# Optimization experiments

Measured on AMD Instinct MI355X. Metric: run time of the kernel, lower is better.

## Reference

```python
"""Hybrid chunk-causal streaming-encoder trunk (YOCO-style dual path).

Layers 0..N_A_LAYERS-1: pre-RMSNorm S5 diagonal state-space mixer (64 groups of 16
channels, each driving a 64-dim complex-diagonal MIMO state, ZOH discretised,
associative scan over positions, Re(C s) + D u, GELU, GLU), then a SwiGLU FFN.
After the last S5 layer (including its FFN) one shared K/V is computed: RMSNorm,
then a single projection to [K1 | K2 | V] with partial rotary on K1/K2.
Layers N_A_LAYERS..DEPTH-1: pre-RMSNorm differential attention (own queries Q1/Q2,
learned lambda, per-head RMSNorm, (1 - lambda_init) scale, output projection)
reading the shared K/V under the block-causal chunk mask, then a SwiGLU FFN.
Final RMSNorm.

Input  x: (BATCH, SEQ, D_MODEL) float32.  Output: (BATCH, SEQ, D_MODEL).
"""
import math
import jax, jax.numpy as jnp
from jax import lax

D_MODEL = 1024
BATCH = 1
SEQ = 16384
DEPTH = 2

CHUNK = 64
N_A_LAYERS = DEPTH // 2
N_B_LAYERS = DEPTH - N_A_LAYERS
SSM_GROUP = 16
N_GROUPS = D_MODEL // SSM_GROUP
SSM_STATE = 64
DT_MIN = 1e-3
DT_MAX = 1e-1
N_HEADS = 8
HEAD_DIM = 64
V_DIM = 2 * HEAD_DIM
ROT_DIM = HEAD_DIM // 4
ROPE_THETA = 500000.0
Q_BLOCK = 128
LAMBDA_INIT_STD = 0.1
FFN_HIDDEN = ((8 * D_MODEL + 3 * 256 - 1) // (3 * 256)) * 256
EPS = 1e-6


def rmsnorm(x, g):
    xf = x.astype(jnp.float32)
    xf = xf * lax.rsqrt(jnp.mean(xf * xf, axis=-1, keepdims=True) + EPS)
    return (xf * g.astype(jnp.float32)).astype(x.dtype)


def apply_partial_rope(x, pos):
    half = ROT_DIM // 2
    inv_freq = ROPE_THETA ** (-jnp.arange(half, dtype=jnp.float32) * 2.0 / ROT_DIM)
    ang = pos.astype(jnp.float32)[:, None] * inv_freq[None, :]
    cos = jnp.cos(ang)[None, :, None, :]
    sin = jnp.sin(ang)[None, :, None, :]
    xf = x.astype(jnp.float32)
    x1 = xf[..., :half]
    x2 = xf[..., half:ROT_DIM]
    rest = xf[..., ROT_DIM:]
    return jnp.concatenate([x1 * cos - x2 * sin, x2 * cos + x1 * sin, rest], axis=-1)


def swiglu(hn, w1, w3, w2):
    return (jax.nn.silu(hn @ w1) * (hn @ w3)) @ w2


def _cdiag_combine(e1, e2):
    a1r, a1i, b1r, b1i = e1
    a2r, a2i, b2r, b2i = e2
    return (a2r * a1r - a2i * a1i,
            a2r * a1i + a2i * a1r,
            a2r * b1r - a2i * b1i + b2r,
            a2r * b1i + a2i * b1r + b2i)


def s5_mixer(u, lam_re, lam_im, log_dt, b_re, b_im, c_re, c_im, d_skip, w_glu):
    f32 = jnp.float32
    bsz, L, _ = u.shape
    uf = u.astype(f32)
    lr, li = lam_re.astype(f32), lam_im.astype(f32)
    dt = jnp.exp(log_dt.astype(f32))[:, None]
    mag = jnp.exp(lr * dt)
    abar_re, abar_im = mag * jnp.cos(li * dt), mag * jnp.sin(li * dt)
    nr, ni = abar_re - 1.0, abar_im
    den = lr * lr + li * li
    fr = (nr * lr + ni * li) / den
    fi = (ni * lr - nr * li) / den
    br, bi = b_re.astype(f32), b_im.astype(f32)
    bb_re = fr[..., None] * br - fi[..., None] * bi
    bb_im = fr[..., None] * bi + fi[..., None] * br
    ug = uf.reshape(bsz, L, N_GROUPS, SSM_GROUP)
    bu_re = jnp.einsum('blgc,gpc->blgp', ug, bb_re)
    bu_im = jnp.einsum('blgc,gpc->blgp', ug, bb_im)
    a_re = jnp.broadcast_to(abar_re, bu_re.shape)
    a_im = jnp.broadcast_to(abar_im, bu_im.shape)
    _, _, s_re, s_im = lax.associative_scan(_cdiag_combine, (a_re, a_im, bu_re, bu_im), axis=1)
    y = (jnp.einsum('blgp,gcp->blgc', s_re, c_re.astype(f32))
         - jnp.einsum('blgp,gcp->blgc', s_im, c_im.astype(f32)))
    y = y.reshape(bsz, L, D_MODEL) + d_skip.astype(f32) * uf
    z = jax.nn.gelu(y)
    za, zb = jnp.split(z @ w_glu.astype(f32), 2, axis=-1)
    return (za * jax.nn.sigmoid(zb)).astype(u.dtype)


def shared_kv(h, kv_norm_g, w_kv, pos):
    bsz, L, _ = h.shape
    kv = rmsnorm(h, kv_norm_g) @ w_kv
    hk = N_HEADS * HEAD_DIM
    k1 = kv[..., :hk].reshape(bsz, L, N_HEADS, HEAD_DIM)
    k2 = kv[..., hk:2 * hk].reshape(bsz, L, N_HEADS, HEAD_DIM)
    v = kv[..., 2 * hk:].reshape(bsz, L, N_HEADS, V_DIM).astype(jnp.float32)
    return apply_partial_rope(k1, pos), apply_partial_rope(k2, pos), v


def diff_attention(hn, k1, k2, v, w_q, lq1, lk1, lq2, lk2, subln_g, w_o, lam_init, pos):
    f32 = jnp.float32
    bsz, L, _ = hn.shape
    hq = N_HEADS * HEAD_DIM
    q = hn @ w_q
    q1 = apply_partial_rope(q[..., :hq].reshape(bsz, L, N_HEADS, HEAD_DIM), pos)
    q2 = apply_partial_rope(q[..., hq:].reshape(bsz, L, N_HEADS, HEAD_DIM), pos)
    lam = (jnp.exp(jnp.sum(lq1.astype(f32) * lk1.astype(f32)))
           - jnp.exp(jnp.sum(lq2.astype(f32) * lk2.astype(f32))) + lam_init)
    nblk = L // Q_BLOCK
    q1b = q1.reshape(bsz, nblk, Q_BLOCK, N_HEADS, HEAD_DIM).transpose(1, 0, 2, 3, 4)
    q2b = q2.reshape(bsz, nblk, Q_BLOCK, N_HEADS, HEAD_DIM).transpose(1, 0, 2, 3, 4)
    qpos = pos.reshape(nblk, Q_BLOCK)
    k_chunk = pos // CHUNK
    scale = HEAD_DIM ** -0.5

    def block(args):
        q1c, q2c, qp = args
        mask = (k_chunk[None, :] <= (qp // CHUNK)[:, None])[None, None]
        s1 = jnp.einsum('bqhd,bkhd->bhqk', q1c, k1) * scale
        s2 = jnp.einsum('bqhd,bkhd->bhqk', q2c, k2) * scale
        p1 = jax.nn.softmax(jnp.where(mask, s1, -jnp.inf), axis=-1)
        p2 = jax.nn.softmax(jnp.where(mask, s2, -jnp.inf), axis=-1)
        return jnp.einsum('bhqk,bkhe->bqhe', p1 - lam * p2, v)

    o = lax.map(block, (q1b, q2b, qpos))
    o = o.transpose(1, 0, 2, 3, 4).reshape(bsz, L, N_HEADS, V_DIM)
    o = rmsnorm(o, subln_g) * (1.0 - lam_init)
    return o.reshape(bsz, L, N_HEADS * V_DIM).astype(hn.dtype) @ w_o


def setup_inputs(seed: int = 0) -> dict:
    key = jax.random.key(seed)
    ks = jax.random.split(key, 32)
    f32 = jnp.float32
    D, F, G, P, C = D_MODEL, FFN_HIDDEN, N_GROUPS, SSM_STATE, SSM_GROUP
    nrm = lambda k, shape, s: jax.random.normal(k, shape, f32) * s
    x = jax.random.normal(ks[0], (BATCH, SEQ, D), f32)
    norm_mix_g = 1.0 + nrm(ks[1], (DEPTH, D), 0.02)
    norm_ffn_g = 1.0 + nrm(ks[2], (DEPTH, D), 0.02)
    ffn_w1 = nrm(ks[3], (DEPTH, D, F), D ** -0.5)
    ffn_w3 = nrm(ks[4], (DEPTH, D, F), D ** -0.5)
    ffn_w2 = nrm(ks[5], (DEPTH, F, D), F ** -0.5)
    ssm_lam_re = -0.5 + nrm(ks[6], (N_A_LAYERS, G, P), 0.01)
    ssm_lam_im = math.pi * jnp.arange(P, dtype=f32)[None, None, :] + nrm(ks[7], (N_A_LAYERS, G, P), 0.01)
    ssm_log_dt = jax.random.uniform(ks[8], (N_A_LAYERS, G), f32, math.log(DT_MIN), math.log(DT_MAX))
    ssm_b_re = nrm(ks[9], (N_A_LAYERS, G, P, C), (0.5 / C) ** 0.5)
    ssm_b_im = nrm(ks[10], (N_A_LAYERS, G, P, C), (0.5 / C) ** 0.5)
    ssm_c_re = nrm(ks[11], (N_A_LAYERS, G, C, P), (0.5 / P) ** 0.5)
    ssm_c_im = nrm(ks[12], (N_A_LAYERS, G, C, P), (0.5 / P) ** 0.5)
    ssm_d = nrm(ks[13], (N_A_LAYERS, D), 1.0)
    ssm_w_glu = nrm(ks[14], (N_A_LAYERS, D, 2 * D), D ** -0.5)
    kv_norm_g = 1.0 + nrm(ks[15], (D,), 0.02)
    w_kv = nrm(ks[16], (D, 2 * N_HEADS * HEAD_DIM + N_HEADS * V_DIM), D ** -0.5)
    attn_w_q = nrm(ks[17], (N_B_LAYERS, D, 2 * N_HEADS * HEAD_DIM), D ** -0.5)
    attn_lq1 = nrm(ks[18], (N_B_LAYERS, HEAD_DIM), LAMBDA_INIT_STD)
    attn_lk1 = nrm(ks[19], (N_B_LAYERS, HEAD_DIM), LAMBDA_INIT_STD)
    attn_lq2 = nrm(ks[20], (N_B_LAYERS, HEAD_DIM), LAMBDA_INIT_STD)
    attn_lk2 = nrm(ks[21], (N_B_LAYERS, HEAD_DIM), LAMBDA_INIT_STD)
    attn_subln_g = 1.0 + nrm(ks[22], (N_B_LAYERS, V_DIM), 0.02)
    attn_w_o = nrm(ks[23], (N_B_LAYERS, N_HEADS * V_DIM, D), (N_HEADS * V_DIM) ** -0.5)
    final_norm_g = 1.0 + nrm(ks[24], (D,), 0.02)
    return {"x": x, "norm_mix_g": norm_mix_g, "norm_ffn_g": norm_ffn_g,
            "ffn_w1": ffn_w1, "ffn_w3": ffn_w3, "ffn_w2": ffn_w2,
            "ssm_lam_re": ssm_lam_re, "ssm_lam_im": ssm_lam_im, "ssm_log_dt": ssm_log_dt,
            "ssm_b_re": ssm_b_re, "ssm_b_im": ssm_b_im, "ssm_c_re": ssm_c_re, "ssm_c_im": ssm_c_im,
            "ssm_d": ssm_d, "ssm_w_glu": ssm_w_glu, "kv_norm_g": kv_norm_g, "w_kv": w_kv,
            "attn_w_q": attn_w_q, "attn_lq1": attn_lq1, "attn_lk1": attn_lk1,
            "attn_lq2": attn_lq2, "attn_lk2": attn_lk2, "attn_subln_g": attn_subln_g,
            "attn_w_o": attn_w_o, "final_norm_g": final_norm_g}


def reference(x, norm_mix_g, norm_ffn_g, ffn_w1, ffn_w3, ffn_w2,
              ssm_lam_re, ssm_lam_im, ssm_log_dt, ssm_b_re, ssm_b_im, ssm_c_re, ssm_c_im,
              ssm_d, ssm_w_glu, kv_norm_g, w_kv,
              attn_w_q, attn_lq1, attn_lk1, attn_lq2, attn_lk2, attn_subln_g, attn_w_o,
              final_norm_g):
    L = x.shape[1]
    pos = jnp.arange(L, dtype=jnp.int32)
    h = x
    k1 = k2 = v = None
    for l in range(DEPTH):
        hn = rmsnorm(h, norm_mix_g[l])
        if l < N_A_LAYERS:
            h = h + s5_mixer(hn, ssm_lam_re[l], ssm_lam_im[l], ssm_log_dt[l],
                             ssm_b_re[l], ssm_b_im[l], ssm_c_re[l], ssm_c_im[l],
                             ssm_d[l], ssm_w_glu[l])
        else:
            if l == N_A_LAYERS:
                k1, k2, v = shared_kv(h, kv_norm_g, w_kv, pos)
            j = l - N_A_LAYERS
            lam_init = 0.8 - 0.6 * math.exp(-0.3 * l)
            h = h + diff_attention(hn, k1, k2, v, attn_w_q[j], attn_lq1[j], attn_lk1[j],
                                   attn_lq2[j], attn_lk2[j], attn_subln_g[j], attn_w_o[j],
                                   lam_init, pos)
        h = h + swiglu(rmsnorm(h, norm_ffn_g[l]), ffn_w1[l], ffn_w3[l], ffn_w2[l])
    return rmsnorm(h, final_norm_g)
```

## Files before the change

kernel.hip:

```cpp
#include <hip/hip_runtime.h>
#include <hip/hip_cooperative_groups.h>
#include <stdint.h>
#include <string.h>
#include <stdio.h>
namespace cg = cooperative_groups;

typedef unsigned short bf16_t;
typedef short bf16x8 __attribute__((ext_vector_type(8)));
typedef float f32x16 __attribute__((ext_vector_type(16)));
typedef float f32x4 __attribute__((ext_vector_type(4)));
typedef float f32x2 __attribute__((ext_vector_type(2)));
typedef unsigned u32x4 __attribute__((ext_vector_type(4)));
typedef unsigned u32x2 __attribute__((ext_vector_type(2)));

#define L_SEQ 16384
#define DM 1024
#define FFN 2816
#define NTHREADS 512
#ifndef REP_ATTN
#define REP_ATTN 1
#endif
#ifndef REP_UP
#define REP_UP 1
#endif
// ... 35 lines not shown
static constexpr size_t OFF_SPREV = OFF_B + 44 * MiB;
static constexpr size_t OFF_HB = OFF_B;
static constexpr size_t OFF_ON = OFF_B + 32 * MiB;

struct WJob { const float* src; bf16_t* dst; const float* gain; int K; int N; int ldsrc; int col0; int mode; int rowoff; float scale; int tile0; int ntn; int pad; };

struct Params {
    const float *x, *norm_mix_g, *norm_ffn_g, *ffn_w1, *ffn_w3, *ffn_w2;
    const float *lam_re, *lam_im, *log_dt, *b_re, *b_im, *c_re, *c_im, *ssm_d, *w_glu;
    const float *kv_norm_g, *w_kv, *w_q, *lq1, *lk1, *lq2, *lk2, *subln_g, *w_o, *final_g;
    float* out;
    char* ws;
    WJob jobs[12];
    int njobs; int ntiles_w;
};

__device__ __forceinline__ int get_tid(int wave_s) { int t = wave_s * 64 + (int)__builtin_amdgcn_mbcnt_hi(~0u, __builtin_amdgcn_mbcnt_lo(~0u, 0u)); asm volatile("" : "+v"(t)); return t; }
__device__ __forceinline__ unsigned pk_bf16(float lo, float hi) { unsigned r; asm("v_cvt_pk_bf16_f32 %0, %1, %2" : "=v"(r) : "v"(lo), "v"(hi)); return r; }
__device__ __forceinline__ float bf_lo(unsigned u) { return __uint_as_float(u << 16); }
__device__ __forceinline__ float bf_hi(unsigned u) { return __uint_as_float(u & 0xffff0000u); }
__device__ __forceinline__ float fast_rcp(float x) { return __builtin_amdgcn_rcpf(x); }
__device__ __forceinline__ float fast_exp2(float x) { return __builtin_amdgcn_exp2f(x); }
__device__ __forceinline__ float sigmoidf_(float x) { return fast_rcp(1.0f + fast_exp2(-1.4426950408889634f * x)); }
__device__ __forceinline__ float gelu_tanh(float x) {
    const float u = 0.7978845608028654f * x * (1.0f + 0.044715f * x * x);
    return x * fast_rcp(1.0f + fast_exp2(-2.8853900817779268f * u));
}

struct Seg { const bf16_t* W; long wrs; long wkhi; const bf16_t* X; long xrs; long xkhi; };

struct TileCtx { int wn, wm, lane; };

template <class Epi>
__device__ __forceinline__ void gemm_tile(const int wave_s, char* lds, const Seg s0, const int nk0_, const Seg s1, const int nk1_, Epi& epi) {
    int tid = get_tid(wave_s);
    const int lane = tid & 63;
    const int wn = wave_s >> 2, wm = wave_s & 3;
    const int lr = lane & 31, h = lane >> 5;
    const int nk0 = nk0_ * 2, nk1 = nk1_ * 2, nk = nk0 + nk1;
    const int cch = (lane & 3) ^ ((lane >> 4) & 3);
    const int row0 = wave_s * 32 + (lane >> 2);
    f32x16 acc[4][2];
#pragma unroll
    for (int a = 0; a < 4; ++a)
#pragma unroll
        for (int b = 0; b < 2; ++b)
#pragma unroll
            for (int r = 0; r < 16; ++r) acc[a][b][r] = 0.f;
    auto issue = [&](int t) {
        const bool first = t < nk0;
        const bf16_t* W = first ? s0.W : s1.W; const bf16_t* X = first ? s0.X : s1.X;
        const long wrs = first ? s0.wrs : s1.wrs, xrs = first ? s0.xrs : s1.xrs;
        const long wkhi = first ? s0.wkhi : s1.wkhi, xkhi = first ? s0.xkhi : s1.xkhi;
        const int kt = first ? t : t - nk0;
        const long kc = kt * 2 + (cch >> 1);
        const bf16_t* wp = W + (long)row0 * wrs + kc * wkhi + (cch & 1) * 8;
        const bf16_t* xp = X + (long)row0 * xrs + kc * xkhi + (cch & 1) * 8;
        char* st = lds + (t & 3) * 32768 + wave_s * 2048;
        __builtin_amdgcn_global_load_lds((const unsigned*)wp, (__attribute__((address_space(3))) unsigned*)(st), 16, 0, 0);
        __builtin_amdgcn_global_load_lds((const unsigned*)(wp + 16 * wrs), (__attribute__((address_space(3))) unsigned*)(st + 1024), 16, 0, 0);
        __builtin_amdgcn_global_load_lds((const unsigned*)xp, (__attribute__((address_space(3))) unsigned*)(st + 16384), 16, 0, 0);
        __builtin_amdgcn_global_load_lds((const unsigned*)(xp + 16 * xrs), (__attribute__((address_space(3))) unsigned*)(st + 16384 + 1024), 16, 0, 0);
    };
    const int sw = (lr >> 2) & 3;
    const int aoff = (wn * 128 + lr) * 64, boff = 16384 + (wm * 64 + lr) * 64;
    const int ch0 = ((0 + h) ^ sw) << 4, ch1 = ((2 + h) ^ sw) << 4;
    bf16x8 a0[4], b0[2], a1[4], b1[2];
    epi.pre(wm, lane, wn);
    issue(0); issue(1); issue(2); issue(3);
    asm volatile("s_waitcnt vmcnt(12)" ::: "memory");
    __builtin_amdgcn_s_barrier(); asm volatile("" ::: "memory");
#pragma unroll
    for (int nb = 0; nb < 4; ++nb) a0[nb] = *(const bf16x8*)(lds + aoff + nb * 2048 + ch0);
#pragma unroll
    for (int mb = 0; mb < 2; ++mb) b0[mb] = *(const bf16x8*)(lds + boff + mb * 2048 + ch0);
    for (int t = 0; t < nk; ++t) {
        const char* st = lds + (t & 3) * 32768;
#pragma unroll
        for (int nb = 0; nb < 4; ++nb) a1[nb] = *(const bf16x8*)(st + aoff + nb * 2048 + ch1);
#pragma unroll
        for (int mb = 0; mb < 2; ++mb) b1[mb] = *(const bf16x8*)(st + boff + mb * 2048 + ch1);
#pragma unroll
        for (int nb = 0; nb < 4; ++nb)
#pragma unroll
            for (int mb = 0; mb < 2; ++mb) acc[nb][mb] = __builtin_amdgcn_mfma_f32_32x32x16_bf16(a0[nb], b0[mb], acc[nb][mb], 0, 0, 0);
        const int rem = nk - 1 - t;
        if (rem >= 3) asm volatile("s_waitcnt vmcnt(8)" ::: "memory");
        else if (rem == 2) asm volatile("s_waitcnt vmcnt(4)" ::: "memory");
        else asm volatile("s_waitcnt vmcnt(0)" ::: "memory");
        asm volatile("s_waitcnt lgkmcnt(0)" ::: "memory");
        __builtin_amdgcn_s_barrier(); asm volatile("" ::: "memory");
        if (t + 4 < nk) issue(t + 4);
        if (t + 1 < nk) {
            const char* sn = lds + ((t + 1) & 3) * 32768;
#pragma unroll
            for (int nb = 0; nb < 4; ++nb) a0[nb] = *(const bf16x8*)(sn + aoff + nb * 2048 + ch0);
#pragma unroll
            for (int mb = 0; mb < 2; ++mb) b0[mb] = *(const bf16x8*)(sn + boff + mb * 2048 + ch0);
        }
#pragma unroll
        for (int nb = 0; nb < 4; ++nb)
#pragma unroll
            for (int mb = 0; mb < 2; ++mb) acc[nb][mb] = __builtin_amdgcn_mfma_f32_32x32x16_bf16(a1[nb], b1[mb], acc[nb][mb], 0, 0, 0);
    }
    TileCtx c; c.wn = wn; c.wm = wm; c.lane = lane;
    epi(acc, c);
}

template <int NPART>
__device__ __forceinline__ float rstd_from(const float* ssq, int token) {
    float v[NPART];
#pragma unroll
    for (int i = 0; i < NPART; ++i) v[i] = ssq[(size_t)i * L_SEQ + token];
    float s = 0.f;
#pragma unroll
    for (int i = 0; i < NPART; ++i) s += v[i];
    return rsqrtf(s * (1.0f / DM) + EPSV);
}

__device__ __forceinline__ u32x4 widen8(u32x2 A, u32x2 B) {
    const auto r0 = __builtin_amdgcn_permlane32_swap(A[0], B[0], false, false);
    const auto r1 = __builtin_amdgcn_permlane32_swap(A[1], B[1], false, false);
    u32x4 o; o[0] = r0[0]; o[1] = r1[0]; o[2] = r0[1]; o[3] = r1[1]; return o;
}

struct EpiSloc {
    float* dst;
    __device__ __forceinline__ void pre(int, int, int) {}
    __device__ __forceinline__ void operator()(f32x16 (&acc)[4][2], const TileCtx& c) const {
        if (c.wn != 0) return;
        const int lr = c.lane & 31, h = c.lane >> 5;
#pragma unroll
        for (int mb = 0; mb < 2; ++mb) { const int m = c.wm * 64 + mb * 32 + lr;
#pragma unroll
            for (int nb = 0; nb < 4; ++nb)
#pragma unroll
                for (int rq = 0; rq < 4; ++rq) { const int n = nb * 32 + rq * 8 + 4 * h;
// ... 72 lines not shown
};

struct EpiRes {
    float* out; bf16_t* hb; float* ssq; int n0, m0;
    __device__ __forceinline__ void pre(int, int, int) {}
    __device__ __forceinline__ void operator()(f32x16 (&acc)[4][2], const TileCtx& c) const {
        const int lr = c.lane & 31, h = c.lane >> 5;
#pragma unroll
        for (int mb = 0; mb < 2; ++mb) { const int m = m0 + c.wm * 64 + mb * 32 + lr; float s = 0.f;
            const size_t rowoff = (size_t)m * DM + n0 + c.wn * 128 + 4 * h;
#pragma unroll
            for (int np = 0; np < 2; ++np) {
                f32x4 o[8];
#pragma unroll
                for (int q = 0; q < 8; ++q) o[q] = *(const f32x4*)(out + rowoff + (np * 2 + (q >> 2)) * 32 + (q & 3) * 8);
                asm volatile("" ::: "memory");
#pragma unroll
                for (int q = 0; q < 8; ++q) { const int nb = np * 2 + (q >> 2), rq = q & 3; const size_t off = rowoff + nb * 32 + rq * 8;
#pragma unroll
                    for (int e = 0; e < 4; ++e) { o[q][e] += acc[nb][mb][4 * rq + e]; s += o[q][e] * o[q][e]; }
                    *(f32x4*)(out + off) = o[q]; }
                if (hb) {
#pragma unroll
                    for (int q = 0; q < 8; q += 2) { u32x2 A, B; A[0] = pk_bf16(o[q][0], o[q][1]); A[1] = pk_bf16(o[q][2], o[q][3]); B[0] = pk_bf16(o[q + 1][0], o[q + 1][1]); B[1] = pk_bf16(o[q + 1][2], o[q + 1][3]);
                        *(u32x4*)(hb + (size_t)m * DM + n0 + c.wn * 128 + (np * 2 + (q >> 2)) * 32 + (q & 3) * 8 + 8 * h) = widen8(A, B); } }
                asm volatile("" ::: "memory");
            }
            s += __shfl_xor(s, 32);
            if (h == 0) ssq[(size_t)((n0 >> 8) * 2 + c.wn) * L_SEQ + m] = s; }
    }
};

struct EpiKvq {
    const float* ssq; char* ws; int n0, m0; float rsv[2];
    __device__ __forceinline__ void pre(int wm, int lane, int) {
#pragma unroll
        for (int mb = 0; mb < 2; ++mb) rsv[mb] = rstd_from<8>(ssq, m0 + wm * 64 + mb * 32 + (lane & 31)); }
    __device__ __forceinline__ void operator()(f32x16 (&acc)[4][2], const TileCtx& c) const {
        const int lr = c.lane & 31, h = c.lane >> 5;
        const bool isV = (n0 >= 1024 && n0 < 2048);
#pragma unroll
        for (int mb = 0; mb < 2; ++mb) { const int m = m0 + c.wm * 64 + mb * 32 + lr; const float rs = rsv[mb];
            if (isV) {
                const int mp = (m & ~12) | ((m & 4) << 1) | ((m & 8) >> 1);
                bf16_t* vt = (bf16_t*)(ws + OFF_VT);
#pragma unroll
                for (int nb = 0; nb < 4; ++nb)
#pragma unroll
                    for (int r = 0; r < 16; ++r) { const int nl = n0 - 1024 + c.wn * 128 + nb * 32 + (r & 3) + 8 * (r >> 2) + 4 * h;
                        vt[(size_t)nl * L_SEQ + mp] = (bf16_t)(pk_bf16(acc[nb][mb][r] * rs, 0.f) & 0xffffu); }
            } else {
                size_t base; int nl;
                if (n0 < 512) { base = OFF_K1; nl = n0; } else if (n0 < 1024) { base = OFF_K2; nl = n0 - 512; } else if (n0 < 2560) { base = OFF_Q1; nl = n0 - 2048; } else { base = OFF_Q2; nl = n0 - 2560; }
                bf16_t* dst = (bf16_t*)(ws + base);
                float cs[4], sn[4];
#pragma unroll
                for (int e = 0; e < 4; ++e) { const int i = 4 * h + e;
                    const float invf = (i == 0) ? 1.0f : (i == 1) ? 0.19391188f : (i == 2) ? 0.037601817f : (i == 3) ? 0.0072914392f : (i == 4) ? 0.0014142136f : (i == 5) ? 0.00027423282f : (i == 6) ? 5.3176997e-05f : 1.0311653e-05f;
                    const float ang = (float)m * invf; double rev = (double)ang * 0.15915494309189535; rev -= rint(rev); const float fr = (float)rev;
                    cs[e] = __builtin_amdgcn_cosf(fr); sn[e] = __builtin_amdgcn_sinf(fr); }
#pragma unroll
                for (int nb = 0; nb < 4; ++nb) {
                    const int nn = nl + c.wn * 128 + nb * 32; const int head = nn >> 6, d0 = nn & 63;
                    float v[16];
#pragma unroll
                    for (int r = 0; r < 16; ++r) v[r] = acc[nb][mb][r] * rs;
                    if (d0 == 0) {
#pragma unroll
                        for (int e = 0; e < 4; ++e) { const float x1 = v[e], x2 = v[4 + e]; v[e] = x1 * cs[e] - x2 * sn[e]; v[4 + e] = x2 * cs[e] + x1 * sn[e]; }
                    }
#pragma unroll
                    for (int rq = 0; rq < 4; rq += 2) { u32x2 A, B; A[0] = pk_bf16(v[4 * rq], v[4 * rq + 1]); A[1] = pk_bf16(v[4 * rq + 2], v[4 * rq + 3]);
                        B[0] = pk_bf16(v[4 * rq + 4], v[4 * rq + 5]); B[1] = pk_bf16(v[4 * rq + 6], v[4 * rq + 7]);
                        *(u32x4*)(dst + ((size_t)head * L_SEQ + m) * 64 + d0 + rq * 8 + 8 * h) = widen8(A, B); }
                }
            } }
    }
};

__device__ __forceinline__ void s5_tables(const int wave_s, const Params& p, int g, char* lds) {
    f32x2* apow = (f32x2*)lds;
    f32x2* bb = apow + 65 * 64;
    f32x2* cc = bb + 1024;
    f32x2* zf = cc + 1024;
    int tid = get_tid(wave_s); asm volatile("" : "+v"(tid));
    const float dt = expf(p.log_dt[g]);
    for (int e = tid; e < 65 * 64; e += NTHREADS) {
        const int lag = e >> 6, pp = e & 63;
        const float lr = p.lam_re[g * 64 + pp], li = p.lam_im[g * 64 + pp];
        const float mag = expf(lr * dt * (float)lag);
        double rev = (double)li * (double)dt * (double)lag * 0.15915494309189535; rev -= rint(rev);
        const float fr = (float)rev;
        f32x2 v; v[0] = mag * __builtin_amdgcn_cosf(fr); v[1] = mag * __builtin_amdgcn_sinf(fr); apow[e] = v;
    }
    if (tid < 64) {
        const float lr = p.lam_re[g * 64 + tid], li = p.lam_im[g * 64 + tid];
        const float em1 = expm1f(lr * dt);
        double rev = (double)li * (double)dt * 0.15915494309189535; const double rh = rev * 0.5; rev -= rint(rev);
        const double rh2 = rh - rint(rh);
        const float cth = __builtin_amdgcn_cosf((float)rev), sth = __builtin_amdgcn_sinf((float)rev), shalf = __builtin_amdgcn_sinf((float)rh2);
        const float nr = em1 * cth - 2.0f * shalf * shalf, ni = (1.0f + em1) * sth;
        const float den = lr * lr + li * li;
        f32x2 f; f[0] = (nr * lr + ni * li) / den; f[1] = (ni * lr - nr * li) / den; zf[tid] = f;
    }
    __syncthreads();
    for (int e = tid; e < 1024; e += NTHREADS) {
        const int pp = e >> 4;
        const float br = p.b_re[(size_t)g * 1024 + e], bi = p.b_im[(size_t)g * 1024 + e];
        const f32x2 f = zf[pp]; f32x2 v; v[0] = f[0] * br - f[1] * bi; v[1] = f[0] * bi + f[1] * br; bb[e] = v;
// ... 39 lines not shown
}

__device__ __forceinline__ void wtile(const int wave_s, const Params& p, int t, char* lds) {
    int j = 0;
    for (int i = 1; i < p.njobs; ++i) if (t >= p.jobs[i].tile0) j = i;
    const WJob& J = p.jobs[j];
    const int lt = t - J.tile0, kt = lt / J.ntn, nt = lt - kt * J.ntn;
    const int k0 = kt * 64, nl0 = nt * 256;
    float* T = (float*)lds;
    int tid = get_tid(wave_s); asm volatile("" : "+v"(tid));
    const int c4 = (tid & 63) * 4, kb = tid >> 6;
    f32x4 v[8];
#pragma unroll
    for (int i = 0; i < 8; ++i) v[i] = *(const f32x4*)(J.src + (size_t)(k0 + kb + 8 * i) * J.ldsrc + J.col0 + nl0 + c4);
#pragma unroll
    for (int i = 0; i < 8; ++i) { const int kk = kb + 8 * i; float sc = J.scale; if (J.gain) sc *= J.gain[k0 + kk];
        T[kk * 257 + c4] = v[i][0] * sc; T[kk * 257 + c4 + 1] = v[i][1] * sc; T[kk * 257 + c4 + 2] = v[i][2] * sc; T[kk * 257 + c4 + 3] = v[i][3] * sc; }
    __syncthreads();
    { const int nn = tid >> 1, kh = (tid & 1) * 32;
        const int n = nl0 + nn; int row = (J.mode == 0) ? n : ((n >> 3) * 16 + (n & 7) + (J.mode == 2 ? 8 : 0)); row += J.rowoff;
        bf16_t* d = J.dst + (size_t)row * J.K + k0 + kh;
#pragma unroll
        for (int q = 0; q < 4; ++q) { float w[8];
#pragma unroll
            for (int e = 0; e < 8; ++e) w[e] = T[(kh + q * 8 + e) * 257 + nn];
            u32x4 o; o[0] = pk_bf16(w[0], w[1]); o[1] = pk_bf16(w[2], w[3]); o[2] = pk_bf16(w[4], w[5]); o[3] = pk_bf16(w[6], w[7]);
            *(u32x4*)(d + q * 8) = o; } }
    __syncthreads();
}

__device__ __forceinline__ void rms0_item(const int wave_s, const Params& p, int item) {
    const int lane = get_tid(wave_s) & 63, wid = wave_s;
    bf16_t* hn0 = (bf16_t*)(p.ws + OFF_HN0);
    for (int r = 0; r < 8; ++r) {
        const int row = item * 64 + wid * 8 + r;
        f32x4 v[4]; float s = 0.f;
#pragma unroll
        for (int i = 0; i < 4; ++i) { v[i] = *(const f32x4*)(p.x + (size_t)row * DM + lane * 4 + 256 * i); s += v[i][0] * v[i][0] + v[i][1] * v[i][1] + v[i][2] * v[i][2] + v[i][3] * v[i][3]; }
#pragma unroll
        for (int o = 32; o >= 1; o >>= 1) s += __shfl_xor(s, o);
        const float rs = rsqrtf(s * (1.0f / DM) + EPSV);
#pragma unroll
        for (int i = 0; i < 4; ++i) { const f32x4 g = *(const f32x4*)(p.norm_mix_g + lane * 4 + 256 * i);
            u32x2 o; o[0] = pk_bf16(v[i][0] * rs * g[0], v[i][1] * rs * g[1]); o[1] = pk_bf16(v[i][2] * rs * g[2], v[i][3] * rs * g[3]);
            { const int col = lane * 4 + 256 * i; *(u32x2*)(hn0 + (size_t)(col >> 4) * 262144 + (size_t)(row >> 6) * 1024 + (row & 63) * 16 + (col & 15)) = o; } }
    }
}

__device__ __forceinline__ void attn_item(const int wave_s, const Params& p, int head, int qb, float lam, char* lds) {
    int tid = get_tid(wave_s); asm volatile("" : "+v"(tid));
    const int lane = tid & 63, wid = tid >> 6;
    const int mp = wid >> 2, g = wid & 3;
    const int lr = lane & 31, h = lane >> 5, sw = (lane >> 1) & 7;
    const bf16_t* K1 = (const bf16_t*)(p.ws + OFF_K1) + (size_t)head * L_SEQ * 64;
    const bf16_t* K2 = (const bf16_t*)(p.ws + OFF_K2) + (size_t)head * L_SEQ * 64;
    const bf16_t* VT = (const bf16_t*)(p.ws + OFF_VT) + (size_t)head * 128 * L_SEQ;
    const bf16_t* Q = (const bf16_t*)(p.ws + (mp ? OFF_Q2 : OFF_Q1)) + (size_t)head * L_SEQ * 64;
    const int q0 = qb * 128 + g * 32;
    bf16x8 qf[4];
#pragma unroll
    for (int s = 0; s < 4; ++s) qf[s] = *(const bf16x8*)(Q + (size_t)(q0 + lr) * 64 + 16 * s + 8 * h);
    const int nkt = 2 * qb + 2;
    const int my_last = 2 * qb + (g >> 1);
    f32x16 O[4];
#pragma unroll
    for (int e = 0; e < 4; ++e)
#pragma unroll
        for (int r = 0; r < 16; ++r) O[e][r] = 0.f;
    float m_run = -1e30f, l_run = 0.f;
    const int lrow = lane >> 3;
    const int ck = (lane & 7) ^ (((wave_s & 1) * 4 + (lane >> 4)) & 7);
    const int cv0 = (lane & 7) ^ (lane >> 4), cv1 = (lane & 7) ^ (4 + (lane >> 4));
    const bf16_t* k1p = K1 + (size_t)(wave_s * 8 + lrow) * 64 + ck * 8;
    const bf16_t* k2p = K2 + (size_t)(wave_s * 8 + lrow) * 64 + ck * 8;
    const bf16_t* v0p = VT + (size_t)(wave_s * 16 + lrow) * L_SEQ + cv0 * 8;
    const bf16_t* v1p = VT + (size_t)(wave_s * 16 + 8 + lrow) * L_SEQ + cv1 * 8;
    auto issue = [&](int kt) {
        char* st = lds + (kt & 3) * 32768;
        __builtin_amdgcn_global_load_lds((const unsigned*)(k1p + (size_t)kt * 4096), (__attribute__((address_space(3))) unsigned*)(st + wave_s * 1024), 16, 0, 0);
        __builtin_amdgcn_global_load_lds((const unsigned*)(k2p + (size_t)kt * 4096), (__attribute__((address_space(3))) unsigned*)(st + 8192 + wave_s * 1024), 16, 0, 0);
        __builtin_amdgcn_global_load_lds((const unsigned*)(v0p + kt * 64), (__attribute__((address_space(3))) unsigned*)(st + 16384 + wave_s * 2048), 16, 0, 0);
        __builtin_amdgcn_global_load_lds((const unsigned*)(v1p + kt * 64), (__attribute__((address_space(3))) unsigned*)(st + 16384 + wave_s * 2048 + 1024), 16, 0, 0);
    };
    issue(0); issue(1);
    if (nkt > 2) issue(2);
    if (nkt > 2) asm volatile("s_waitcnt vmcnt(8)" ::: "memory");
    else asm volatile("s_waitcnt vmcnt(4)" ::: "memory");
    __builtin_amdgcn_s_barrier(); asm volatile("" ::: "memory");
    const int koff_ = mp * 8192 + lr * 128, voff_ = 16384 + lr * 128;
    int chk[4], chv[4];
#pragma unroll
    for (int s = 0; s < 4; ++s) { chk[s] = ((2 * s + h) ^ sw) << 4; chv[s] = chk[s]; }
    bf16x8 kf[8], vf[8];
#pragma unroll
    for (int i = 0; i < 8; ++i) kf[i] = *(const bf16x8*)(lds + koff_ + (i >> 2) * 4096 + chk[i & 3]);
    for (int kt = 0; kt < nkt; ++kt) {
        const bool active = kt <= my_last;
        const char* stg = lds + (kt & 3) * 32768;
        f32x16 S[2];
        bf16x8 pf[2][2];
        if (active) {
#pragma unroll
            for (int kb = 0; kb < 2; ++kb) {
#pragma unroll
                for (int r = 0; r < 16; ++r) S[kb][r] = 0.f;
#pragma unroll
                for (int s = 0; s < 4; ++s) S[kb] = __builtin_amdgcn_mfma_f32_32x32x16_bf16(kf[kb * 4 + s], qf[s], S[kb], 0, 0, 0);
            }
#pragma unroll
            for (int i = 0; i < 8; ++i) vf[i] = *(const bf16x8*)(stg + voff_ + (i & 3) * 4096 + chv[i >> 2]);
            __builtin_amdgcn_sched_barrier(0);
            float mt = S[0][0];
#pragma unroll
            for (int r = 1; r < 16; ++r) mt = fmaxf(mt, S[0][r]);
#pragma unroll
            for (int r = 0; r < 16; ++r) mt = fmaxf(mt, S[1][r]);
            mt = fmaxf(mt, __shfl_xor(mt, 32));
            const bool need = mt > m_run + 8.0f;
            if (__any(need)) {
                const float mnew = need ? mt : m_run;
                const float alpha = fast_exp2(m_run - mnew);
                m_run = mnew; l_run *= alpha;
#pragma unroll
                for (int e = 0; e < 4; ++e)
#pragma unroll
                    for (int r = 0; r < 16; ++r) O[e][r] *= alpha;
            }
            float ls = 0.f;
#pragma unroll
            for (int kb = 0; kb < 2; ++kb)
#pragma unroll
                for (int s = 0; s < 2; ++s) { float e_[8];
#pragma unroll
                    for (int j = 0; j < 8; ++j) { e_[j] = fast_exp2(S[kb][8 * s + j] - m_run); ls += e_[j]; }
                    u32x4 pk; pk[0] = pk_bf16(e_[0], e_[1]); pk[1] = pk_bf16(e_[2], e_[3]); pk[2] = pk_bf16(e_[4], e_[5]); pk[3] = pk_bf16(e_[6], e_[7]);
                    pf[kb][s] = __builtin_bit_cast(bf16x8, pk); }
            l_run += ls;
        }
        const int rem = nkt - 1 - kt;
        if (rem >= 2) asm volatile("s_waitcnt vmcnt(4)" ::: "memory");
        else asm volatile("s_waitcnt vmcnt(0)" ::: "memory");
        __builtin_amdgcn_s_barrier(); asm volatile("" ::: "memory");
        if (kt + 3 < nkt) issue(kt + 3);
        if (kt + 1 <= my_last) {
            const char* sn = lds + ((kt + 1) & 3) * 32768;
#pragma unroll
            for (int i = 0; i < 8; ++i) kf[i] = *(const bf16x8*)(sn + koff_ + (i >> 2) * 4096 + chk[i & 3]);
        }
        __builtin_amdgcn_sched_barrier(0);
        if (active) {
#pragma unroll
            for (int i = 0; i < 8; ++i) O[i & 3] = __builtin_amdgcn_mfma_f32_32x32x16_bf16(vf[i], pf[0][i >> 2], O[i & 3], 0, 0, 0);
#pragma unroll
            for (int i = 0; i < 8; ++i) vf[i] = *(const bf16x8*)(stg + voff_ + (i & 3) * 4096 + (((4 + 2 * (i >> 2) + h) ^ sw) << 4));
#pragma unroll
            for (int i = 0; i < 8; ++i) O[i & 3] = __builtin_amdgcn_mfma_f32_32x32x16_bf16(vf[i], pf[1][i >> 2], O[i & 3], 0, 0, 0);
        }
    }
    __syncthreads();
    const float lt = l_run + __shfl_xor(l_run, 32);
    const float inv = fast_rcp(lt) * (mp ? lam : 1.0f);
    float* ex = (float*)lds;
    if (mp == 1) {
#pragma unroll
        for (int e = 0; e < 4; ++e)
#pragma unroll
            for (int r = 0; r < 16; ++r) ex[((g * 4 + e) * 16 + r) * 64 + lane] = O[e][r] * inv;
    }
    __syncthreads();
// ... 119 lines not shown
            for (int v = 0; v < w_; ++v) { const f32x2 c = carry[v * 64 + lane_]; const float nr = pr * sr - pi * si + c[0], ni = pr * si + pi * sr + c[1]; sr = nr; si = ni; }
            bf16_t* sp = (bf16_t*)(ws + OFF_SPREV) + (size_t)g * 256 * 128 + (size_t)(w_ * 32) * 128;
#pragma unroll
            for (int j = 0; j < 32; ++j) {
                sp[j * 128 + lane_] = (bf16_t)(pk_bf16(sr, 0.f) & 0xffffu); sp[j * 128 + 64 + lane_] = (bf16_t)(pk_bf16(si, 0.f) & 0xffffu);
                const float xr = sl[j * 132 + lane_], xi = sl[j * 132 + 64 + lane_];
                const float nr = a[0] * sr - a[1] * si + xr, ni = a[0] * si + a[1] * sr + xi; sr = nr; si = ni;
            }
        }
        __syncthreads();
    }
    gbar(wave_s, bar, xst);
    for (int rep = 0; rep < REP_S5; ++rep)
    for (int t0 = bid; t0 < 256; t0 += nb) {
        const int t = (nb == 256) ? ((t0 & 7) * 32 + (t0 >> 3)) : t0;
        const int g = t >> 2, i = 3 - (t & 3);
        const bf16_t* sprev = (const bf16_t*)(ws + OFF_SPREV) + (size_t)g * 256 * 128;
        Seg s0 = {(const bf16_t*)(ws + OFF_KT) + (size_t)g * 127 * 256 + 63 * 256 + (size_t)(i * 256) * 16, 16, -256, hn0 + (size_t)g * 262144, 1024, 16};
        Seg s1 = {(const bf16_t*)(ws + OFF_W3) + (size_t)g * 1024 * 128 + (size_t)(i * 256) * 128, 128, 16, sprev, 128, 16};
        EpiS5 e = {hn0, p.ssm_d, (bf16_t*)(ws + OFF_Z), g, i * 256};
        gemm_tile(wave_s, lds, s0, 4 * (i + 1), s1, 2, e);
    }
    gbar(wave_s, bar, xst);
    for (int rep = 0; rep < REP_GLU; ++rep)
    for (int r = 0, nt, mt; tile_map(r, bid, nb, 8, nt, mt); ++r) {
        Seg s = {(const bf16_t*)(ws + OFF_WGLU) + (size_t)nt * 256 * DM, DM, 16, (const bf16_t*)(ws + OFF_Z) + (size_t)mt * 256 * 16, 16, 262144};
        EpiGlu e = {p.x, p.out, hb, ssq0, nt * 256, mt * 256};
        gemm_tile(wave_s, lds, s, 16, nul, 0, e);
    }
    gbar(wave_s, bar, xst);
#pragma unroll
    for (int layer = 0; layer < 2; ++layer) {
        if (layer == 1) {
            for (int rep = 0; rep < REP_KVQ; ++rep)
            for (int r = 0, nt, mt; tile_map(r, bid, nb, 12, nt, mt); ++r) {
                Seg s = {(const bf16_t*)(ws + OFF_WKVQ) + (size_t)nt * 256 * DM, DM, 16, hb + (size_t)mt * 256 * DM, DM, 16};
                EpiKvq e = {ssq1, ws, nt * 256, mt * 256, {0.f, 0.f}};
                gemm_tile(wave_s, lds, s, 16, nul, 0, e);
            }
            gbar(wave_s, bar, xst);
            {
                float a1 = 0.f, a2 = 0.f;
                for (int i = 0; i < 64; ++i) { a1 += p.lq1[i] * p.lk1[i]; a2 += p.lq2[i] * p.lk2[i]; }
                const float lam = expf(a1) - expf(a2) + LAM_INIT;
                for (int rep = 0; rep < REP_ATTN; ++rep)
                for (int it = bid; it < 1024; it += nb) {
                    const int head = it & 7, r = it >> 3, rnd = r >> 5, j = r & 31;
                    const int qb = (rnd == 0) ? 127 - j : (rnd == 1) ? 64 + j : (rnd == 2) ? 63 - j : j;
                    attn_item(wave_s, p, head, qb, lam, lds);
                }
            }
            gbar(wave_s, bar, xst);
            for (int r = 0, nt, mt; tile_map(r, bid, nb, 4, nt, mt); ++r) {
                Seg s = {(const bf16_t*)(ws + OFF_WO) + (size_t)nt * 256 * DM, DM, 16, (const bf16_t*)(ws + OFF_ON) + (size_t)mt * 256 * DM, DM, 16};
                EpiRes e = {p.out, hb, ssq2, nt * 256, mt * 256};
                gemm_tile(wave_s, lds, s, 16, nul, 0, e);
            }
            gbar(wave_s, bar, xst);
        }
        {
            const bf16_t* wup = (const bf16_t*)(ws + (layer ? OFF_WUP1 : OFF_WUP0));
            for (int rep = 0; rep < REP_UP; ++rep)
            for (int r = 0, nt, mt; tile_map(r, bid, nb, 22, nt, mt); ++r) {
                Seg s = {wup + (size_t)nt * 256 * DM, DM, 16, hb + (size_t)mt * 256 * DM, DM, 16};
                if (layer == 0) { EpiUp<16> e = {ssq0, (bf16_t*)(ws + OFF_ACT), nt * 256, mt * 256, {0.f, 0.f}}; gemm_tile(wave_s, lds, s, 16, nul, 0, e); }
                else { EpiUp<8> e = {ssq2, (bf16_t*)(ws + OFF_ACT), nt * 256, mt * 256, {0.f, 0.f}}; gemm_tile(wave_s, lds, s, 16, nul, 0, e); }
            }
        }
        gbar(wave_s, bar, xst);
        {
            const bf16_t* wdn = (const bf16_t*)(ws + (layer ? OFF_WDN1 : OFF_WDN0));
            for (int r = 0, nt, mt; tile_map(r, bid, nb, 4, nt, mt); ++r) {
                Seg s = {wdn + (size_t)nt * 256 * FFN, FFN, 16, (const bf16_t*)(ws + OFF_ACT) + (size_t)mt * 256 * FFN, FFN, 16};
                EpiRes e = {p.out, layer ? (bf16_t*)nullptr : hb, layer ? ssq3 : ssq1, nt * 256, mt * 256};
                gemm_tile(wave_s, lds, s, FFN / 64, nul, 0, e);
            }
        }
        gbar(wave_s, bar, xst);
    }
    {
        const int lane = get_tid(wave_s) & 63, wid = wave_s;
        for (int row = bid * 8 + wid; row < L_SEQ; row += nb * 8) {
            float s = 0.f;
            for (int i = 0; i < 8; ++i) s += ssq3[(size_t)i * L_SEQ + row];
            const float rs = rsqrtf(s * (1.0f / DM) + EPSV);
#pragma unroll
            for (int i = 0; i < 4; ++i) { const size_t off = (size_t)row * DM + lane * 4 + 256 * i;
                f32x4 v = *(const f32x4*)(p.out + off); const f32x4 g = *(const f32x4*)(p.final_g + lane * 4 + 256 * i);
                v[0] *= rs * g[0]; v[1] *= rs * g[1]; v[2] *= rs * g[2]; v[3] *= rs * g[3]; *(f32x4*)(p.out + off) = v; }
        }
    }
}

static void add_job(Params& P, int& nt, const float* src, bf16_t* dst, const float* gain, int K, int N, int ld, int col0, int mode, int rowoff, float scale) {
    WJob& J = P.jobs[P.njobs++];
    J.src = src; J.dst = dst; J.gain = gain; J.K = K; J.N = N; J.ldsrc = ld; J.col0 = col0; J.mode = mode; J.rowoff = rowoff; J.scale = scale; J.tile0 = nt; J.ntn = N / 256; J.pad = 0;
    nt += (K / 64) * (N / 256);
}

// ... 39 lines not shown
```

Before: 2.103 ms.

## Prefetch next GEMM tile during epilogue, stage V transpose in LDS, tweak softmax

The GEMM tile routine can now issue the first four k-step loads of the next tile before running the current epilogue, so the prologue latency overlaps epilogue work in the KVQ and FFN-up loops. V-tile tiles skip this prefetch because their epilogue now writes the transposed V into LDS and then stores it to global memory with coalesced 16-byte writes, replacing scattered 2-byte stores. Attention softmax folds the running-max subtraction into the MFMA accumulator init, uses a permlane swap for the cross-half max, and accumulates the row sum with packed adds. The RMSNorm pre-pass batches row loads four at a time and hoists the gain loads. The prefetch and the LDS staging share the same LDS buffer, so correctness depends on the epilogue not overwriting stages still in flight.

```diff
diff --git a/kernel.hip b/kernel.hip
--- a/kernel.hip
+++ b/kernel.hip
@@ -91,7 +91,8 @@
 struct TileCtx { int wn, wm, lane; };
 
 template <class Epi>
-__device__ __forceinline__ void gemm_tile(const int wave_s, char* lds, const Seg s0, const int nk0_, const Seg s1, const int nk1_, Epi& epi) {
+__device__ __forceinline__ void gemm_tile(const int wave_s, char* lds, const Seg s0, const int nk0_, const Seg s1, const int nk1_, Epi& epi,
+                                          const bool pro_done = false, const bool has_next = false, const Seg nx = Seg{nullptr, 0, 0, nullptr, 0, 0}) {
     int tid = get_tid(wave_s);
     const int lane = tid & 63;
     const int wn = wave_s >> 2, wm = wave_s & 3;
@@ -126,7 +127,7 @@
     const int ch0 = ((0 + h) ^ sw) << 4, ch1 = ((2 + h) ^ sw) << 4;
     bf16x8 a0[4], b0[2], a1[4], b1[2];
     epi.pre(wm, lane, wn);
-    issue(0); issue(1); issue(2); issue(3);
+    if (!pro_done) { issue(0); issue(1); issue(2); issue(3); }
     asm volatile("s_waitcnt vmcnt(12)" ::: "memory");
     __builtin_amdgcn_s_barrier(); asm volatile("" ::: "memory");
 #pragma unroll
@@ -162,6 +163,19 @@
 #pragma unroll
             for (int mb = 0; mb < 2; ++mb) acc[nb][mb] = __builtin_amdgcn_mfma_f32_32x32x16_bf16(a1[nb], b1[mb], acc[nb][mb], 0, 0, 0);
     }
+    if (has_next) {
+#pragma unroll
+        for (int t = 0; t < 4; ++t) {
+            const long kc = t * 2 + (cch >> 1);
+            const bf16_t* wp = nx.W + (long)row0 * nx.wrs + kc * nx.wkhi + (cch & 1) * 8;
+            const bf16_t* xp = nx.X + (long)row0 * nx.xrs + kc * nx.xkhi + (cch & 1) * 8;
+            char* st = lds + t * 32768 + wave_s * 2048;
+            __builtin_amdgcn_global_load_lds((const unsigned*)wp, (__attribute__((address_space(3))) unsigned*)(st), 16, 0, 0);
+            __builtin_amdgcn_global_load_lds((const unsigned*)(wp + 16 * nx.wrs), (__attribute__((address_space(3))) unsigned*)(st + 1024), 16, 0, 0);
+            __builtin_amdgcn_global_load_lds((const unsigned*)xp, (__attribute__((address_space(3))) unsigned*)(st + 16384), 16, 0, 0);
+            __builtin_amdgcn_global_load_lds((const unsigned*)(xp + 16 * nx.xrs), (__attribute__((address_space(3))) unsigned*)(st + 16384 + 1024), 16, 0, 0);
+        }
+    }
     TileCtx c; c.wn = wn; c.wm = wm; c.lane = lane;
     epi(acc, c);
 }
@@ -300,7 +314,7 @@
 };
 
 struct EpiKvq {
-    const float* ssq; char* ws; int n0, m0; float rsv[2];
+    const float* ssq; char* ws; char* ldsb; int n0, m0; float rsv[2];
     __device__ __forceinline__ void pre(int wm, int lane, int) {
 #pragma unroll
         for (int mb = 0; mb < 2; ++mb) rsv[mb] = rstd_from<8>(ssq, m0 + wm * 64 + mb * 32 + (lane & 31)); }
@@ -310,13 +324,13 @@
 #pragma unroll
         for (int mb = 0; mb < 2; ++mb) { const int m = m0 + c.wm * 64 + mb * 32 + lr; const float rs = rsv[mb];
             if (isV) {
-                const int mp = (m & ~12) | ((m & 4) << 1) | ((m & 8) >> 1);
-                bf16_t* vt = (bf16_t*)(ws + OFF_VT);
+                const int ml = c.wm * 64 + mb * 32 + lr;
+                const int mp = (ml & ~12) | ((ml & 4) << 1) | ((ml & 8) >> 1);
 #pragma unroll
                 for (int nb = 0; nb < 4; ++nb)
 #pragma unroll
-                    for (int r = 0; r < 16; ++r) { const int nl = n0 - 1024 + c.wn * 128 + nb * 32 + (r & 3) + 8 * (r >> 2) + 4 * h;
-                        vt[(size_t)nl * L_SEQ + mp] = (bf16_t)(pk_bf16(acc[nb][mb][r] * rs, 0.f) & 0xffffu); }
+                    for (int r = 0; r < 16; ++r) { const int nl = c.wn * 128 + nb * 32 + (r & 3) + 8 * (r >> 2) + 4 * h;
+                        *(bf16_t*)(ldsb + nl * 528 + mp * 2) = (bf16_t)(pk_bf16(acc[nb][mb][r] * rs, 0.f) & 0xffffu); }
             } else {
                 size_t base; int nl;
                 if (n0 < 512) { base = OFF_K1; nl = n0; } else if (n0 < 1024) { base = OFF_K2; nl = n0 - 512; } else if (n0 < 2560) { base = OFF_Q1; nl = n0 - 2048; } else { base = OFF_Q2; nl = n0 - 2560; }
@@ -343,6 +357,16 @@
                         *(u32x4*)(dst + ((size_t)head * L_SEQ + m) * 64 + d0 + rq * 8 + 8 * h) = widen8(A, B); }
                 }
             } }
+        if (isV) {
+            __syncthreads();
+            bf16_t* vt = (bf16_t*)(ws + OFF_VT) + (size_t)(n0 - 1024) * L_SEQ + m0;
+            const int tid = c.wn * 256 + c.wm * 64 + c.lane;
+#pragma unroll
+            for (int i = 0; i < 16; ++i) { const int q = tid + 512 * i, row = q >> 5, c16 = q & 31;
+                const u32x4 v = *(const u32x4*)(ldsb + row * 528 + c16 * 16);
+                *(u32x4*)(vt + (size_t)row * L_SEQ + c16 * 8) = v; }
+            __syncthreads();
+        }
     }
 };
 
@@ -448,18 +472,30 @@
 __device__ __forceinline__ void rms0_item(const int wave_s, const Params& p, int item) {
     const int lane = get_tid(wave_s) & 63, wid = wave_s;
     bf16_t* hn0 = (bf16_t*)(p.ws + OFF_HN0);
-    for (int r = 0; r < 8; ++r) {
-        const int row = item * 64 + wid * 8 + r;
-        f32x4 v[4]; float s = 0.f;
-#pragma unroll
-        for (int i = 0; i < 4; ++i) { v[i] = *(const f32x4*)(p.x + (size_t)row * DM + lane * 4 + 256 * i); s += v[i][0] * v[i][0] + v[i][1] * v[i][1] + v[i][2] * v[i][2] + v[i][3] * v[i][3]; }
-#pragma unroll
-        for (int o = 32; o >= 1; o >>= 1) s += __shfl_xor(s, o);
-        const float rs = rsqrtf(s * (1.0f / DM) + EPSV);
-#pragma unroll
-        for (int i = 0; i < 4; ++i) { const f32x4 g = *(const f32x4*)(p.norm_mix_g + lane * 4 + 256 * i);
-            u32x2 o; o[0] = pk_bf16(v[i][0] * rs * g[0], v[i][1] * rs * g[1]); o[1] = pk_bf16(v[i][2] * rs * g[2], v[i][3] * rs * g[3]);
-            { const int col = lane * 4 + 256 * i; *(u32x2*)(hn0 + (size_t)(col >> 4) * 262144 + (size_t)(row >> 6) * 1024 + (row & 63) * 16 + (col & 15)) = o; } }
+    f32x4 g[4];
+#pragma unroll
+    for (int i = 0; i < 4; ++i) g[i] = *(const f32x4*)(p.norm_mix_g + lane * 4 + 256 * i);
+    for (int rb = 0; rb < 2; ++rb) {
+        f32x4 v[4][4];
+#pragma unroll
+        for (int r = 0; r < 4; ++r)
+#pragma unroll
+            for (int i = 0; i < 4; ++i) v[r][i] = *(const f32x4*)(p.x + (size_t)(item * 64 + wid * 8 + rb * 4 + r) * DM + lane * 4 + 256 * i);
+#pragma unroll
+        for (int r = 0; r < 4; ++r) {
+            const int row = item * 64 + wid * 8 + rb * 4 + r;
+            float s = 0.f;
+#pragma unroll
+            for (int i = 0; i < 4; ++i) s += v[r][i][0] * v[r][i][0] + v[r][i][1] * v[r][i][1] + v[r][i][2] * v[r][i][2] + v[r][i][3] * v[r][i][3];
+#pragma unroll
+            for (int o = 32; o >= 1; o >>= 1) s += __shfl_xor(s, o);
+            const float rs = rsqrtf(s * (1.0f / DM) + EPSV);
+#pragma unroll
+            for (int i = 0; i < 4; ++i) {
+                u32x2 o; o[0] = pk_bf16(v[r][i][0] * rs * g[i][0], v[r][i][1] * rs * g[i][1]); o[1] = pk_bf16(v[r][i][2] * rs * g[i][2], v[r][i][3] * rs * g[i][3]);
+                const int col = lane * 4 + 256 * i;
+                *(u32x2*)(hn0 + (size_t)(col >> 4) * 262144 + (size_t)(row >> 6) * 1024 + (row & 63) * 16 + (col & 15)) = o; }
+        }
     }
 }
 
@@ -483,7 +519,10 @@
     for (int e = 0; e < 4; ++e)
 #pragma unroll
         for (int r = 0; r < 16; ++r) O[e][r] = 0.f;
-    float m_run = -1e30f, l_run = 0.f;
+    float m_run = 0.f, l_run = 0.f;
+    f32x16 negm;
+#pragma unroll
+    for (int r = 0; r < 16; ++r) negm[r] = 0.f;
     const int lrow = lane >> 3;
     const int ck = (lane & 7) ^ (((wave_s & 1) * 4 + (lane >> 4)) & 7);
     const int cv0 = (lane & 7) ^ (lane >> 4), cv1 = (lane & 7) ^ (4 + (lane >> 4));
@@ -518,10 +557,9 @@
         if (active) {
 #pragma unroll
             for (int kb = 0; kb < 2; ++kb) {
-#pragma unroll
-                for (int r = 0; r < 16; ++r) S[kb][r] = 0.f;
-#pragma unroll
-                for (int s = 0; s < 4; ++s) S[kb] = __builtin_amdgcn_mfma_f32_32x32x16_bf16(kf[kb * 4 + s], qf[s], S[kb], 0, 0, 0);
+                S[kb] = __builtin_amdgcn_mfma_f32_32x32x16_bf16(kf[kb * 4], qf[0], negm, 0, 0, 0);
+#pragma unroll
+                for (int s = 1; s < 4; ++s) S[kb] = __builtin_amdgcn_mfma_f32_32x32x16_bf16(kf[kb * 4 + s], qf[s], S[kb], 0, 0, 0);
             }
 #pragma unroll
             for (int i = 0; i < 8; ++i) vf[i] = *(const bf16x8*)(stg + voff_ + (i & 3) * 4096 + chv[i >> 2]);
@@ -531,26 +569,36 @@
             for (int r = 1; r < 16; ++r) mt = fmaxf(mt, S[0][r]);
 #pragma unroll
             for (int r = 0; r < 16; ++r) mt = fmaxf(mt, S[1][r]);
-            mt = fmaxf(mt, __shfl_xor(mt, 32));
-            const bool need = mt > m_run + 8.0f;
+            { const auto sw2 = __builtin_amdgcn_permlane32_swap(__float_as_uint(mt), __float_as_uint(mt), false, false);
+              mt = fmaxf(__uint_as_float(sw2[0]), __uint_as_float(sw2[1])); }
+            const bool need = (mt > 8.0f) || (kt == 0);
             if (__any(need)) {
-                const float mnew = need ? mt : m_run;
-                const float alpha = fast_exp2(m_run - mnew);
-                m_run = mnew; l_run *= alpha;
+                const float d = need ? mt : 0.f;
+                const float alpha = fast_exp2(-d);
+                m_run += d; l_run *= alpha;
+#pragma unroll
+                for (int r = 0; r < 16; ++r) negm[r] -= d;
+#pragma unroll
+                for (int kb = 0; kb < 2; ++kb)
+#pragma unroll
+                    for (int r = 0; r < 16; ++r) S[kb][r] -= d;
 #pragma unroll
                 for (int e = 0; e < 4; ++e)
 #pragma unroll
                     for (int r = 0; r < 16; ++r) O[e][r] *= alpha;
             }
-            float ls = 0.f;
+            f32x2 ls2 = {0.f, 0.f};
 #pragma unroll
             for (int kb = 0; kb < 2; ++kb)
 #pragma unroll
                 for (int s = 0; s < 2; ++s) { float e_[8];
 #pragma unroll
-                    for (int j = 0; j < 8; ++j) { e_[j] = fast_exp2(S[kb][8 * s + j] - m_run); ls += e_[j]; }
+                    for (int j = 0; j < 8; ++j) e_[j] = fast_exp2(S[kb][8 * s + j]);
+#pragma unroll
+                    for (int j = 0; j < 8; j += 2) { f32x2 t2 = {e_[j], e_[j + 1]}; ls2 += t2; }
                     u32x4 pk; pk[0] = pk_bf16(e_[0], e_[1]); pk[1] = pk_bf16(e_[2], e_[3]); pk[2] = pk_bf16(e_[4], e_[5]); pk[3] = pk_bf16(e_[6], e_[7]);
                     pf[kb][s] = __builtin_bit_cast(bf16x8, pk); }
+            const float ls = ls2[0] + ls2[1];
             l_run += ls;
         }
         const int rem = nkt - 1 - kt;
@@ -736,11 +784,17 @@
 #pragma unroll
     for (int layer = 0; layer < 2; ++layer) {
         if (layer == 1) {
-            for (int rep = 0; rep < REP_KVQ; ++rep)
-            for (int r = 0, nt, mt; tile_map(r, bid, nb, 12, nt, mt); ++r) {
-                Seg s = {(const bf16_t*)(ws + OFF_WKVQ) + (size_t)nt * 256 * DM, DM, 16, hb + (size_t)mt * 256 * DM, DM, 16};
-                EpiKvq e = {ssq1, ws, nt * 256, mt * 256, {0.f, 0.f}};
-                gemm_tile(wave_s, lds, s, 16, nul, 0, e);
+            for (int rep = 0; rep < REP_KVQ; ++rep) {
+                int nt = 0, mt = 0; bool have = tile_map(0, bid, nb, 12, nt, mt), pro = false;
+                for (int r = 0; have; ++r) {
+                    int nnt = 0, nmt = 0; const bool hn = tile_map(r + 1, bid, nb, 12, nnt, nmt);
+                    Seg s = {(const bf16_t*)(ws + OFF_WKVQ) + (size_t)nt * 256 * DM, DM, 16, hb + (size_t)mt * 256 * DM, DM, 16};
+                    Seg sn = {(const bf16_t*)(ws + OFF_WKVQ) + (size_t)nnt * 256 * DM, DM, 16, hb + (size_t)nmt * 256 * DM, DM, 16};
+                    const bool curV = (nt >= 4 && nt < 8);
+                    EpiKvq e = {ssq1, ws, lds, nt * 256, mt * 256, {0.f, 0.f}};
+                    gemm_tile(wave_s, lds, s, 16, nul, 0, e, pro, hn && !curV, sn);
+                    pro = hn && !curV; nt = nnt; mt = nmt; have = hn;
+                }
             }
             gbar(wave_s, bar, xst);
             {
@@ -764,11 +818,16 @@
         }
         {
             const bf16_t* wup = (const bf16_t*)(ws + (layer ? OFF_WUP1 : OFF_WUP0));
-            for (int rep = 0; rep < REP_UP; ++rep)
-            for (int r = 0, nt, mt; tile_map(r, bid, nb, 22, nt, mt); ++r) {
-                Seg s = {wup + (size_t)nt * 256 * DM, DM, 16, hb + (size_t)mt * 256 * DM, DM, 16};
-                if (layer == 0) { EpiUp<16> e = {ssq0, (bf16_t*)(ws + OFF_ACT), nt * 256, mt * 256, {0.f, 0.f}}; gemm_tile(wave_s, lds, s, 16, nul, 0, e); }
-                else { EpiUp<8> e = {ssq2, (bf16_t*)(ws + OFF_ACT), nt * 256, mt * 256, {0.f, 0.f}}; gemm_tile(wave_s, lds, s, 16, nul, 0, e); }
+            for (int rep = 0; rep < REP_UP; ++rep) {
+                int nt = 0, mt = 0; bool have = tile_map(0, bid, nb, 22, nt, mt), pro = false;
+                for (int r = 0; have; ++r) {
+                    int nnt = 0, nmt = 0; const bool hn = tile_map(r + 1, bid, nb, 22, nnt, nmt);
+                    Seg s = {wup + (size_t)nt * 256 * DM, DM, 16, hb + (size_t)mt * 256 * DM, DM, 16};
+                    Seg sn = {wup + (size_t)nnt * 256 * DM, DM, 16, hb + (size_t)nmt * 256 * DM, DM, 16};
+                    if (layer == 0) { EpiUp<16> e = {ssq0, (bf16_t*)(ws + OFF_ACT), nt * 256, mt * 256, {0.f, 0.f}}; gemm_tile(wave_s, lds, s, 16, nul, 0, e, pro, hn, sn); }
+                    else { EpiUp<8> e = {ssq2, (bf16_t*)(ws + OFF_ACT), nt * 256, mt * 256, {0.f, 0.f}}; gemm_tile(wave_s, lds, s, 16, nul, 0, e, pro, hn, sn); }
+                    pro = hn; nt = nnt; mt = nmt; have = hn;
+                }
             }
         }
         gbar(wave_s, bar, xst);
```

Result: no change. 2.097 ms (-0.3%).
